# Kernel tuning notes

Measured on AMD Instinct MI355X. Metric: run time of the kernel, lower is better.

The kernel has to match this reference:

```python
import jax
import jax.numpy as jnp
from jax import lax

D_MODEL = 1024
BATCH = 16
SEQ = 256
DEPTH = 4
DEC_BATCH = 2
DEC_SEQ = 1024
PAST_LEN = 256

GRID_W = 64
EPS = 1e-6
QBLOCK = 128
ROPE_BASE = 10000.0
H_A = 8
NOPE_DIM = 64
ROPE_DIM = 32
V_DIM = 64
QK_DIM = NOPE_DIM + ROPE_DIM
Q_RANK = 256
KV_RANK = 128
W_A = H_A * V_DIM
H_B = 4
DH_B = 128
W_B = H_B * DH_B
CHUNK = 64
W_C = 512
CONV_W = 3
H_D = 8
DH_D = 64
W_D = H_D * DH_D
WIN_R = 8
WIN_C = 16
EVEN_SPLITS = (Q_RANK, KV_RANK, ROPE_DIM, W_A, W_B, W_B, W_B, 2 * H_B, 2 * H_B, W_B, W_B)
EVEN_IN = Q_RANK + KV_RANK + ROPE_DIM + W_A + 5 * W_B + 4 * H_B
ODD_SPLITS = (W_C, W_C, W_C, W_C, W_D, W_D, W_D, W_D)
ODD_IN = 4 * W_C + 4 * W_D


def rms_norm(x, g):
    xf = x.astype(jnp.float32)
    y = xf * lax.rsqrt(jnp.mean(xf * xf, axis=-1, keepdims=True) + EPS)
    return (y * g.astype(jnp.float32)).astype(x.dtype)


def split_cols(u, sizes):
    out, start = [], 0
    for sz in sizes:
        out.append(u[..., start:start + sz])
        start += sz
    return out


def modulation(cond, w, b):
    mod = jax.nn.silu(cond) @ w + b
    shift, scale, gate = jnp.split(mod[:, None, :], 3, axis=-1)
    return shift, scale, gate


def _rotate_half(x, ang):
    cos = jnp.cos(ang)[None, :, None, :].astype(x.dtype)
    sin = jnp.sin(ang)[None, :, None, :].astype(x.dtype)
    x1, x2 = jnp.split(x, 2, axis=-1)
    return jnp.concatenate([x1 * cos - x2 * sin, x1 * sin + x2 * cos], axis=-1)


def axial_rope(x):
    n_tok = x.shape[1]
    t = jnp.arange(n_tok)
    row = (t // GRID_W).astype(jnp.float32)
    col = (t % GRID_W).astype(jnp.float32)
    nf = ROPE_DIM // 4
    inv = ROPE_BASE ** (-jnp.arange(nf, dtype=jnp.float32) / nf)
    xr, xc = jnp.split(x, 2, axis=-1)
    return jnp.concatenate([_rotate_half(xr, row[:, None] * inv), _rotate_half(xc, col[:, None] * inv)], axis=-1)


def rope_tail(x):
    return jnp.concatenate([x[..., :NOPE_DIM], axial_rope(x[..., NOPE_DIM:])], axis=-1)


def block_attention(q, k, v):
    b, sq, h, d = q.shape
    nb = sq // QBLOCK
    scale = d ** -0.5
    qb = jnp.moveaxis(q.reshape(b, nb, QBLOCK, h, d), 1, 0)

    def one_block(qblk):
        s = jnp.einsum('bqhd,bkhd->bhqk', qblk, k, preferred_element_type=jnp.float32) * scale
        p = jax.nn.softmax(s, axis=-1).astype(v.dtype)
        return jnp.einsum('bhqk,bkhd->bqhd', p, v)

    out = lax.map(one_block, qb)
    return jnp.moveaxis(out, 0, 1).reshape(b, sq, h, v.shape[-1])


def mla_keys_values(ckv, kpe, w_kv_b, k_norm):
    b, s, _ = ckv.shape
    kv = (ckv @ w_kv_b).reshape(b, s, H_A, NOPE_DIM + V_DIM)
    k_nope, v = kv[..., :NOPE_DIM], kv[..., NOPE_DIM:]
    k_pe = jnp.broadcast_to(kpe[:, :, None, :], (b, s, H_A, ROPE_DIM))
    k = rms_norm(jnp.concatenate([k_nope, k_pe], axis=-1), k_norm)
    return k, v


def mlstm_chunkwise(q, k, v, i_pre, f_pre, C0, n0, m0):
    b, s, h, d = q.shape
    nc = s // CHUNK

    def chunks(a):
        return jnp.moveaxis(a.reshape((b, nc, CHUNK) + a.shape[2:]), (1, 3), (0, 2))

    xs = (chunks(q), chunks(k * (d ** -0.5)), chunks(v), chunks(i_pre), chunks(jax.nn.log_sigmoid(f_pre)))
    tri = jnp.tril(jnp.ones((CHUNK, CHUNK), dtype=bool))

    def step(carry, inp):
        C, n, m = carry
        qc, kc, vc, ic, lf = inp
        cum = jnp.cumsum(lf, axis=-1)
        inter = cum + m[..., None]
        dmat = jnp.where(tri, cum[..., :, None] - cum[..., None, :] + ic[..., None, :], -jnp.inf)
        m_t = jnp.maximum(inter, jnp.max(dmat, axis=-1))
        w_inter = jnp.exp(inter - m_t)
        sc = jnp.einsum('bhtd,bhsd->bhts', qc, kc) * jnp.exp(dmat - m_t[..., None])
        num = w_inter[..., None] * jnp.einsum('bhtd,bhde->bhte', qc, C) + jnp.einsum('bhts,bhse->bhte', sc, vc)
        qn = w_inter * jnp.einsum('bhtd,bhd->bht', qc, n) + jnp.sum(sc, axis=-1)
        h_out = num / jnp.maximum(jnp.abs(qn), jnp.exp(-m_t))[..., None]
        cum_last = cum[..., -1]
        dec = cum_last[..., None] - cum + ic
        m_new = jnp.maximum(cum_last + m, jnp.max(dec, axis=-1))
        w_state = jnp.exp(cum_last + m - m_new)
        wk = jnp.exp(dec - m_new[..., None])
        C_new = w_state[..., None, None] * C + jnp.einsum('bhs,bhsd,bhse->bhde', wk, kc, vc)
        n_new = w_state[..., None] * n + jnp.einsum('bhs,bhsd->bhd', wk, kc)
        return (C_new, n_new, m_new), h_out

    final, hs = lax.scan(step, (C0, n0, m0), xs)
    h_seq = jnp.moveaxis(hs, (0, 2), (1, 3)).reshape(b, s, h, d)
    return final, h_seq


def mlstm_bidirectional(q, k, v, i_pre, f_pre, C0, n0, m0):
    dt = q.dtype
    q, k, v, i_pre, f_pre = (a.astype(jnp.float32) for a in (q, k, v, i_pre, f_pre))
    C0, n0, m0 = (a.astype(jnp.float32) for a in (C0, n0, m0))
    (Cf, nf, mf), h_f = mlstm_chunkwise(q, k, v, i_pre[:, :, 0], f_pre[:, :, 0], C0[:, 0], n0[:, 0], m0[:, 0])

    def flip(a):
        return jnp.flip(a, axis=1)

    (Cb, nb, mb), h_b = mlstm_chunkwise(flip(q), flip(k), flip(v), flip(i_pre[:, :, 1]), flip(f_pre[:, :, 1]),
                                        C0[:, 1], n0[:, 1], m0[:, 1])
    h = (h_f + flip(h_b)).astype(dt)
    return h, jnp.stack([Cf, Cb], axis=1), jnp.stack([nf, nb], axis=1), jnp.stack([mf, mb], axis=1)


def short_conv(u, w, bias):
    up = jnp.pad(u, ((0, 0), (1, 1), (0, 0)))
    return up[:, :-2] * w[0] + up[:, 1:-1] * w[1] + up[:, 2:] * w[2] + bias


def neighbourhood_attention(q, k, v, k_ctx, v_ctx, rpb):
    b, n, h, d = q.shape
    rows = n // GRID_W
    kr = min(WIN_R, rows)
    scale = d ** -0.5
    r = jnp.arange(rows)
    band = jnp.clip(r - kr // 2, 0, rows - kr)[:, None] + jnp.arange(kr)[None, :]
    col = jnp.arange(GRID_W)
    c0 = jnp.clip(col - WIN_C // 2, 0, GRID_W - WIN_C)
    col_ok = (col[None, :] >= c0[:, None]) & (col[None, :] < c0[:, None] + WIN_C)
    dr = band - r[:, None] + (WIN_R - 1)
    dc = jnp.clip(col[None, :] - col[:, None], -(WIN_C - 1), WIN_C - 1) + (WIN_C - 1)
    bias = rpb[:, dr[:, None, :, None], dc[None, :, None, :]].astype(jnp.float32)
    qg = q.reshape(b, rows, GRID_W, h, d)
    kg = k.reshape(b, rows, GRID_W, h, d)[:, band]
    vg = v.reshape(b, rows, GRID_W, h, d)[:, band].reshape(b, rows, kr * GRID_W, h, d)
    s_win = jnp.einsum('brqhd,brkwhd->bhrqkw', qg, kg, preferred_element_type=jnp.float32) * scale + bias[None]
    s_win = jnp.where(col_ok[None, None, None, :, None, :], s_win, -jnp.inf).reshape(b, h, rows, GRID_W, kr * GRID_W)
    s_ctx = jnp.einsum('brqhd,bkhd->bhrqk', qg, k_ctx, preferred_element_type=jnp.float32) * scale
    p = jax.nn.softmax(jnp.concatenate([s_win, s_ctx], axis=-1), axis=-1).astype(v.dtype)
    p_win, p_ctx = p[..., :kr * GRID_W], p[..., kr * GRID_W:]
    out = jnp.einsum('bhrqk,brkhd->brqhd', p_win, vg) + jnp.einsum('bhrqk,bkhd->brqhd', p_ctx, v_ctx)
    return out.reshape(b, n, h, d)


def even_mixer(h, lp, ctx=None):
    b, s, _ = h.shape
    qa, kva, kpe, g_a, q_m, k_m, v_m, i_m, f_m, o_m, g_m = split_cols(h @ lp['w_in'], EVEN_SPLITS)
    q = rms_norm((rms_norm(qa, lp['q_a_norm']) @ lp['w_q_b']).reshape(b, s, H_A, QK_DIM), lp['q_norm'])
    ckv = rms_norm(kva, lp['kv_a_norm'])
    k, v = mla_keys_values(ckv, kpe, lp['w_kv_b'], lp['k_norm'])
    i_pre = i_m.reshape(b, s, 2, H_B) + lp['b_i']
    f_pre = f_m.reshape(b, s, 2, H_B) + lp['b_f']
    if ctx is None:
        C0 = jnp.zeros((b, 2, H_B, DH_B, DH_B), jnp.float32)
        n0 = jnp.zeros((b, 2, H_B, DH_B), jnp.float32)
        m0 = jnp.zeros((b, 2, H_B), jnp.float32)
    else:
        ckv_c, kpe_c, C0, n0, m0 = ctx
        q, k = rope_tail(q), rope_tail(k)
        k_c, v_c = mla_keys_values(ckv_c, kpe_c, lp['w_kv_b'], lp['k_norm'])
        k = jnp.concatenate([k_c, k], axis=1)
        v = jnp.concatenate([v_c, v], axis=1)
    att = block_attention(q, k, v).reshape(b, s, W_A) * jax.nn.silu(g_a)
    hm, C_fin, n_fin, m_fin = mlstm_bidirectional(
        q_m.reshape(b, s, H_B, DH_B), k_m.reshape(b, s, H_B, DH_B), v_m.reshape(b, s, H_B, DH_B),
        i_pre, f_pre, C0, n0, m0)
    hm = rms_norm(hm, lp['h_norm'].reshape(H_B, DH_B)).reshape(b, s, W_B)
    hm = hm * jax.nn.sigmoid(o_m) * jax.nn.silu(g_m)
    out = jnp.concatenate([att, hm], axis=-1) @ lp['w_out']
    return out, (ckv, kpe, C_fin.astype(h.dtype), n_fin.astype(h.dtype), m_fin.astype(h.dtype))


def odd_mixer(h, lp, ctx=None):
    b, s, _ = h.shape
    xc, bc, cc, g_c, q_d, k_d, v_d, g_d = split_cols(h @ lp['w_in'], ODD_SPLITS)
    conv_out = bc * short_conv(cc * xc, lp['conv_w'], lp['conv_b']) * jax.nn.silu(g_c)
    q = rms_norm(q_d.reshape(b, s, H_D, DH_D), lp['q_norm'])
    k = rms_norm(k_d.reshape(b, s, H_D, DH_D), lp['k_norm'])
    v = v_d.reshape(b, s, H_D, DH_D)
    if ctx is None:
        na = block_attention(q, k, v)
    else:
        k_c, v_c = ctx
        na = neighbourhood_attention(q, k, v, k_c, v_c, lp['rpb'])
    na = na.reshape(b, s, W_D) * jax.nn.silu(g_d)
    out = jnp.concatenate([conv_out, na], axis=-1) @ lp['w_out']
    return out, (k, v)


def setup_inputs(seed: int = 0) -> dict:
    key = jax.random.key(seed)
    keys = jax.random.split(key, 48)
    ks = iter([keys[i] for i in range(48)])

    def nrm(shape, scale=1.0):
        return scale * jax.random.normal(next(ks), shape, jnp.float32)

    def gain(shape):
        return 1.0 + nrm(shape, 0.05)

    ne = (DEPTH + 1) // 2
    no = DEPTH // 2
    D = D_MODEL
    return {
        'x_prompt': nrm((BATCH, SEQ, D)),
        'x_sample': nrm((DEC_BATCH, DEC_SEQ, D)),
        'c': nrm((DEC_BATCH, D)),
        'cache_mla_ckv': nrm((DEC_BATCH, ne, PAST_LEN, KV_RANK)),
        'cache_mla_kpe': nrm((DEC_BATCH, ne, PAST_LEN, ROPE_DIM)),
        'state_mlstm_C': nrm((DEC_BATCH, ne, 2, H_B, DH_B, DH_B), 0.05),
        'state_mlstm_n': nrm((DEC_BATCH, ne, 2, H_B, DH_B), 0.05),
        'state_mlstm_m': 2.0 + nrm((DEC_BATCH, ne, 2, H_B), 0.5),
        'cache_na_k': nrm((DEC_BATCH, no, PAST_LEN, H_D, DH_D)),
        'cache_na_v': nrm((DEC_BATCH, no, PAST_LEN, H_D, DH_D)),
# ... rest of the reference not shown
```

## Files before the change

kernel.hip:

```cpp
#include <hip/hip_runtime.h>
#include <cstdio>
#include <cstdint>
#include <math.h>

#define GAS __attribute__((address_space(1)))
#define LAS __attribute__((address_space(3)))
typedef unsigned short bf16;
typedef unsigned v4u __attribute__((ext_vector_type(4)));
typedef unsigned v2u __attribute__((ext_vector_type(2)));
typedef float f32x4 __attribute__((ext_vector_type(4)));
typedef float f32x2 __attribute__((ext_vector_type(2)));
typedef float f32x16 __attribute__((ext_vector_type(16)));
typedef short bf16x8 __attribute__((ext_vector_type(8)));
typedef __bf16 bh8 __attribute__((ext_vector_type(8)));
typedef __bf16 bh2 __attribute__((ext_vector_type(2)));
typedef GAS unsigned gu32;
#define RLX_AGENT __ATOMIC_RELAXED, __HIP_MEMORY_SCOPE_AGENT
#define LDS_WAIT() asm volatile("s_waitcnt lgkmcnt(0)" ::: "memory")
#define VM_WAIT() asm volatile("s_waitcnt vmcnt(0)" ::: "memory")

constexpr int DM = 1024, NP = 4096, NS = 2048, NT = 6144;
constexpr int UE = 3584, UO = 4096;
constexpr float EPS = 1e-6f;
constexpr int CE_QA = 0, CE_KVA = 256, CE_GA = 384, CE_QM = 896, CE_KM = 1408, CE_VM = 1920, CE_OM = 2432, CE_GM = 2944, CE_KPE = 3456;
// ... 14 lines not shown
constexpr size_t WS_C0T = 45 * MiB;
constexpr size_t WS_H = 47 * MiB;
constexpr size_t WS_U = 59 * MiB;
constexpr size_t WS_Z = 107 * MiB;
constexpr size_t WS_GATES = 119 * MiB;
constexpr size_t WS_Q = 120 * MiB;
constexpr size_t WS_KM = 129 * MiB;
constexpr size_t WS_VTM = 139 * MiB;
constexpr size_t WS_VTO = 146 * MiB;
constexpr size_t WS_LT = 152 * MiB;
constexpr size_t WS_NL = 200 * MiB;
constexpr size_t WS_CTB = 201 * MiB;
constexpr size_t WS_NPV = 225 * MiB;
constexpr size_t WS_MPV = 226 * MiB;
constexpr size_t WS_KFO = 227 * MiB;
constexpr int KROWS = 6656;

__device__ __forceinline__ unsigned pk2(float lo, float hi) { f32x2 v = {lo, hi}; bh2 b = __builtin_convertvector(v, bh2); return __builtin_bit_cast(unsigned, b); }
__device__ __forceinline__ float bf2f(unsigned u16) { return __builtin_bit_cast(float, u16 << 16); }
__device__ __forceinline__ float bflo(unsigned u) { return __builtin_bit_cast(float, u << 16); }
__device__ __forceinline__ float bfhi(unsigned u) { return __builtin_bit_cast(float, u & 0xffff0000u); }
__device__ __forceinline__ float silu_f(float x) { return x / (1.f + __expf(-x)); }
__device__ __forceinline__ float sigmoid_f(float x) { return 1.f / (1.f + __expf(-x)); }
__device__ __forceinline__ float logsigmoid_f(float x) { return fminf(x, 0.f) - log1pf(expf(-fabsf(x))); }
__device__ __forceinline__ int cond_of_row(int r) { return r < NP ? 0 : 1 + ((r - NP) >> 10); }
__device__ __forceinline__ float wave_sum(float v) {
#pragma unroll
    for (int o = 1; o < 64; o <<= 1) v += __shfl_xor(v, o);
    return v;
}
// ... 37 lines not shown
    __host__ __device__ bool next(int i, Unit& u) const {
        const long L = (long)i * G + c; if (L >= nwg) return false;
        int wgid = (int)L; { const int q = nwg / NXCD, r = nwg % NXCD, xcd = wgid % NXCD, off = wgid / NXCD; wgid = (xcd < r ? xcd * (q + 1) : r * (q + 1) + (xcd - r) * q) + off; }
        const int nig = WGM * nN, gid = wgid / nig, fm = gid * WGM, gsz = (nM - fm) < WGM ? (nM - fm) : WGM;
        u.pm = fm + ((wgid % nig) % gsz); u.pn = (wgid % nig) / gsz; return true;
    }
    __device__ __forceinline__ void a_ready(const Unit&) const {}
    __device__ __forceinline__ void done(const Unit&) const {}
};

__device__ __forceinline__ int pg8_opaque(int x) { asm volatile("" : "+v"(x)); return x; }
__device__ __forceinline__ unsigned cvt_pk_bf16(float lo, float hi) { unsigned r; asm volatile("v_cvt_pk_bf16_f32 %0, %1, %2" : "=v"(r) : "v"(lo), "v"(hi)); return r; }

struct EpiU {
    static constexpr bool PERM = true, AFTER_DRAIN = false;
    bf16_t* U; int ldu; float* gates; bf16_t* vto; bf16_t* kfo;
    __device__ __forceinline__ void operator()(const f32x4 (&acc)[2][2][4][2], const Unit& u, int wr, int wc, int fr, int fq) const {
        const int row0 = u.pm * BMA + wr * WRA + fr, col0 = u.pn * BM + wc * 32 + 8 * fq;
        const bool dog = gates != nullptr && u.pn == 13 && wc == 1 && fq < 2;
        const bool dov = vto != nullptr && (u.pn == 12 || u.pn == 13);
        const bool dok = kfo != nullptr && (u.pn == 10 || u.pn == 11);
#pragma unroll
        for (int ai = 0; ai < 2; ++ai)
#pragma unroll
            for (int m = 0; m < MA; ++m) {
                const int row = row0 + ai * HA + m * 16;
#pragma unroll
                for (int bj = 0; bj < 2; ++bj) {
                    const f32x4 v0 = acc[ai][bj][m][0], v1 = acc[ai][bj][m][1];
                    const int col = col0 + bj * HALF;
                    u32x4 w; w.x = cvt_pk_bf16(v0[0], v0[1]); w.y = cvt_pk_bf16(v0[2], v0[3]); w.z = cvt_pk_bf16(v1[0], v1[1]); w.w = cvt_pk_bf16(v1[2], v1[3]);
                    *(u32x4*)(U + (size_t)row * ldu + col) = w;
                    if (bj == 1 && dog) { float* g = gates + (size_t)row * 16 + 8 * fq; *(f32x4*)g = v0; *(f32x4*)(g + 4) = v1; }
                    if (dok) { const int cc = col - 2560, hd = cc >> 6, d = cc & 63;
                        *(u32x4*)(kfo + ((size_t)((row >> 5) * 8 + hd) * 4 + (d >> 4)) * 512 + (((d >> 3) & 1) * 32 + (row & 31)) * 8) = w; }
                    if (dov) { const int cc = col - 3072, hd = cc >> 6, dv = cc & 63, t16 = row & 15;
                        bf16_t* vp = vto + ((size_t)((row >> 5) * 8 + hd) * 4 + (dv >> 5) * 2 + ((row >> 4) & 1)) * 512 + (((t16 >> 2) & 1) * 32 + (dv & 31)) * 8 + 4 * (t16 >> 3) + (t16 & 3);
                        vp[0] = (bf16_t)(w.x & 0xffffu); vp[8] = (bf16_t)(w.x >> 16); vp[16] = (bf16_t)(w.y & 0xffffu); vp[24] = (bf16_t)(w.y >> 16);
                        vp[32] = (bf16_t)(w.z & 0xffffu); vp[40] = (bf16_t)(w.z >> 16); vp[48] = (bf16_t)(w.w & 0xffffu); vp[56] = (bf16_t)(w.w >> 16);
                    }
                }
            }
    }
};

struct EpiY {
    static constexpr bool PERM = true, AFTER_DRAIN = false;
    float* Y; const float* ysp; const float* yss; const float* mod_l;
// ... 197 lines not shown
            else XB_SPIN(xb_ld(&bar[XB_TOPGEN]) == tg, bar);
            __builtin_amdgcn_fence(__ATOMIC_ACQUIRE, "agent");
            xb_add(&bar[XB_XGEN(b.x)], 1u);
            asm volatile("s_waitcnt vmcnt(0)" ::: "memory");
        } else {
            XB_SPIN(xb_ld(&bar[XB_XGEN(b.x)]) == gen, bar);
            __builtin_amdgcn_fence(__ATOMIC_ACQUIRE, "agent");
            asm volatile("s_waitcnt vmcnt(0)" ::: "memory");
        }
    }
    __syncthreads();
}

constexpr int NWAVES = 8, NTHR = 512;
constexpr int LDS_BYTES = 147456;
constexpr int MISC_OFF = 131072 + 320;
constexpr int CW_BAR = 4096;

struct Args {
    const float* in[32];
    float* out;
    unsigned char* ws;
    int ph_lo, ph_hi;
};

struct Ctx {
    LAS unsigned char* lds;
    unsigned char* ldsg;
    int tid, lane, wave, G, bid;
};

// ... 484 lines not shown
    const int g0 = 6 * kpart;
    KVf<4> fa, fb;
    const bf16 *kpa, *vpa, *kpb, *vpb; int rka, rkb, kca, kcb, bia, bib; bool wa, wb;
    na_block_ptrs(g0, rb, R0s, h, lane, KFO, VTO, kc, vc, kpa, vpa, rka, wa, kca, bia);
    load_kv<4>(fa, kpa, vpa);
#pragma unroll 1
    for (int g = 0; g < 6; g += 2) {
        na_block_ptrs(g0 + g + 1, rb, R0s, h, lane, KFO, VTO, kc, vc, kpb, vpb, rkb, wb, kcb, bib);
        load_kv<4>(fb, kpb, vpb);
        attn_compute<4>(st, qa, fa, rk + rka, hh, wa, kca, rb + bia - rr + 7, cq, c0, rpbs);
        if (g + 2 < 6) { na_block_ptrs(g0 + g + 2, rb, R0s, h, lane, KFO, VTO, kc, vc, kpa, vpa, rka, wa, kca, bia); load_kv<4>(fa, kpa, vpa); }
        attn_compute<4>(st, qa, fb, rk + rkb, hh, wb, kcb, rb + bib - rr + 7, cq, c0, rpbs);
    }
    attn_merge_store<4>(st, part, w, lane, U + (size_t)row * UO + CO_GD + h * 64, Z + (size_t)row * DM + 512 + h * 64);
}
__device__ __forceinline__ float scan_incl_sum(float v, int lane) {
#pragma unroll
    for (int o = 1; o < 64; o <<= 1) { const float t = __shfl_up(v, o); if (lane >= o) v += t; }
    return v;
}
__device__ __forceinline__ float scan_incl_max(float v, int lane) {
#pragma unroll
    for (int o = 1; o < 64; o <<= 1) { const float t = __shfl_up(v, o); if (lane >= o) v = fmaxf(v, t); }
    return v;
}
__device__ __forceinline__ float scan_incl_max_rev(float v, int lane) {
#pragma unroll
    for (int o = 1; o < 64; o <<= 1) { const float t = __shfl_down(v, o); if (lane + o < 64) v = fmaxf(v, t); }
    return v;
}
// ... 4 lines not shown
    for (int i = 0; i < 2; ++i) { const int c = wave * 2 + i;
        const v4u raw = *(const v4u*)(src + (size_t)lane * pitch + 8 * c);
        float x[8] = {bflo(raw.x), bfhi(raw.x), bflo(raw.y), bfhi(raw.y), bflo(raw.z), bfhi(raw.z), bflo(raw.w), bfhi(raw.w)};
        if (w0) { const float s0 = w0[lane] * KSC, s1 = w1[lane] * KSC;
#pragma unroll
            for (int e = 0; e < 8; ++e) { d0[(8 * c + e) * 72 + lane] = (bf16)(pk2(x[e] * s0, 0.f) & 0xffffu); d1[(8 * c + e) * 72 + lane] = (bf16)(pk2(x[e] * s1, 0.f) & 0xffffu); }
        } else {
            const unsigned rr[4] = {raw.x, raw.y, raw.z, raw.w};
#pragma unroll
            for (int e = 0; e < 8; ++e) d0[(8 * c + e) * 72 + lane] = (bf16)((rr[e >> 1] >> (16 * (e & 1))) & 0xffffu);
        }
    }
}

__device__ __forceinline__ void unit_mlstm_L(const Args& a, const Ctx& X, int j, int h, int gc) {
    const bf16* U = (const bf16*)(a.ws + WS_U); const float* GT = (const float*)(a.ws + WS_GATES);
    float* AG = (float*)(a.ws + WS_AG); float* LT = (float*)(a.ws + WS_LT); float* NL = (float*)(a.ws + WS_NL);
    float* wgt = (float*)X.ldsg;
    bf16* KwT = (bf16*)(X.ldsg + 1024);
    bf16* VT = (bf16*)(X.ldsg + 1024 + 36864);
    const int tid = opaque_v(X.tid), lane = tid & 63, w = opaque_s(X.wave), r = lane & 31, hh = lane >> 5, R0 = gc * 64;
    if (w < 2) { const int dir = w; const int row = R0 + lane;
        const float lf = logsigmoid_f(GT[(size_t)row * 16 + 8 + dir * 4 + h] + a.in[22][j * 8 + dir * 4 + h]);
        const float ii = GT[(size_t)row * 16 + dir * 4 + h] + a.in[21][j * 8 + dir * 4 + h];
        const float P = scan_incl_sum(lf, lane); const float T = __shfl(P, 63);
        const float dec = (dir == 0 ? (T - P) : (P - lf)) + ii;
        const float am = wave_max(dec);
        wgt[dir * 64 + lane] = expf(dec - am);
        if (lane == 0) { AG[((dir * 4 + h) * 96 + gc) * 2] = am; AG[((dir * 4 + h) * 96 + gc) * 2 + 1] = T; }
    }
    __syncthreads();
    stage_T(U + (size_t)R0 * UE + CE_KM + h * 128, UE, KwT, wgt, KwT + 128 * 72, wgt + 64, w, lane);
    stage_T(U + (size_t)R0 * UE + CE_VM + h * 128, UE, VT, nullptr, nullptr, nullptr, w, lane);
    __syncthreads();
    { const int dir = w >> 2, db = w & 3; const size_t ub = (size_t)((dir * 4 + h) * 96 + gc);
      bh8 bfr[4];
#pragma unroll
      for (int ks = 0; ks < 4; ++ks) bfr[ks] = ld16(KwT + dir * 128 * 72 + (32 * db + r) * 72 + 16 * ks + 8 * hh);
#pragma unroll
      for (int eb = 0; eb < 4; ++eb) { f32x16 acc;
#pragma unroll
          for (int i = 0; i < 16; ++i) acc[i] = 0.f;
#pragma unroll
          for (int ks = 0; ks < 4; ++ks) acc = mfma32(ld16(VT + (32 * eb + r) * 72 + 16 * ks + 8 * hh), bfr[ks], acc);
          float* dst = LT + ub * 16384 + 32 * db + r;
#pragma unroll
          for (int i = 0; i < 16; ++i) dst[(32 * eb + crow(i, hh)) * 128] = acc[i]; }
      if (tid < 256) { const int dr = tid >> 7, d = tid & 127; const bf16* p = KwT + dr * 128 * 72 + d * 72; float s = 0.f;
#pragma unroll 8
          for (int q = 0; q < 64; ++q) s += bf2f(p[q]);
          NL[(size_t)((dr * 4 + h) * 96 + gc) * 128 + d] = s; } }
    __syncthreads();
}

template <int NC, int NV>
__device__ __forceinline__ void scan_body(const Args& a, int j, int tid, int dir, int h, int gc0, int sl, int initmat  , long outsb  ) {
    const float* AG = (const float*)(a.ws + WS_AG); const float* LT = (const float*)(a.ws + WS_LT); const float* NL = (const float*)(a.ws + WS_NL);
    bf16* CTB = (bf16*)(a.ws + WS_CTB); float* NPV = (float*)(a.ws + WS_NPV); float* MPV = (float*)(a.ws + WS_MPV);
    const size_t ub0 = (size_t)((dir * 4 + h) * 96 + gc0);
    const int e0 = sl * (NV * 2048) + tid * 4;
    f32x4 Lv[NC][NV]; float nl[NC];
    const bool don = tid < 128 && sl == 0;
#pragma unroll
    for (int c = 0; c < NC; ++c) {
#pragma unroll
// ... 25 lines not shown
        for (int i = 0; i < NV; ++i) { const int idx = e0 + 2048 * i, e = idx >> 7, d = idx & 127; float* o = a.out + O_C + (size_t)outsb * 16384 + e;
            o[(d + 0) * 128] = Cs[i].x; o[(d + 1) * 128] = Cs[i].y; o[(d + 2) * 128] = Cs[i].z; o[(d + 3) * 128] = Cs[i].w; }
        if (don) a.out[O_N + (size_t)outsb * 128 + tid] = ns;
        if (tid == 0 && sl == 0) a.out[O_M + outsb] = m;
    }
}
__device__ __forceinline__ void unit_mlstm_scan(const Args& a, const Ctx& X, int j, int s) {
    const int tid = opaque_v(X.tid);
    if (s < 256) { const int sl = s & 1, q = s >> 1, b = q >> 3, h = (q >> 1) & 3, dir = q & 1;
        scan_body<4, 4>(a, j, tid, dir, h, 4 * b, sl, -1, (long)((b * 2 + j) * 2 + dir) * 4 + h); }
    else { const int v = s - 256, sl = v & 7, q = v >> 3, bs = q >> 3, h = (q >> 1) & 3, dir = q & 1;
        scan_body<16, 1>(a, j, tid, dir, h, 64 + 16 * bs, sl, ((bs * 2 + j) * 2 + dir) * 4 + h, -1); }
}

__device__ __forceinline__ void unit_mlstm_out(const Args& a, const Ctx& X, int j, int h, int gc) {
    const bf16* U = (const bf16*)(a.ws + WS_U); const float* GT = (const float*)(a.ws + WS_GATES);
    const bf16* CTB = (const bf16*)(a.ws + WS_CTB); const float* NPV = (const float*)(a.ws + WS_NPV); const float* MPV = (const float*)(a.ws + WS_MPV);
    bf16* Z = (bf16*)(a.ws + WS_Z);
    unsigned char* L = X.ldsg;
    bf16* Qs = (bf16*)L; bf16* Ks = (bf16*)(L + 17408); bf16* VT = (bf16*)(L + 34816); bf16* CT = (bf16*)(L + 53248);
    float* ctm = (float*)(L + 122880); float* bb = ctm + 128; float* wint = bb + 128; float* emt = wint + 128;
    float* nprev = emt + 128;
    float* ssq = nprev + 256;
    const int tid = opaque_v(X.tid), lane = tid & 63, w = opaque_s(X.wave), r = lane & 31, hh = lane >> 5, R0 = gc * 64;
#pragma unroll
    for (int i = 0; i < 2; ++i) { const int q = tid + 512 * i, row = q >> 4, cc = q & 15;
        *(v4u*)(Qs + row * 136 + 8 * cc) = *(const v4u*)(U + (size_t)(R0 + row) * UE + CE_QM + h * 128 + 8 * cc);
        *(v4u*)(Ks + row * 136 + 8 * cc) = *(const v4u*)(U + (size_t)(R0 + row) * UE + CE_KM + h * 128 + 8 * cc); }
#pragma unroll
    for (int dir = 0; dir < 2; ++dir) { const size_t ub = (size_t)((dir * 4 + h) * 96 + gc);
#pragma unroll
        for (int i = 0; i < 4; ++i) { const int q = tid + 512 * i, e = q >> 4, cc = q & 15;
            *(v4u*)(CT + dir * 128 * 136 + e * 136 + 8 * cc) = *(const v4u*)(CTB + ub * 16384 + e * 128 + 8 * cc); } }
    if (tid < 256) nprev[tid] = NPV[(size_t)(((tid >> 7) * 4 + h) * 96 + gc) * 128 + (tid & 127)];
    stage_T(U + (size_t)R0 * UE + CE_VM + h * 128, UE, VT, nullptr, nullptr, nullptr, w, lane);
    if (w < 2) { const int dir = w; const int row = R0 + lane;
        const float lf = logsigmoid_f(GT[(size_t)row * 16 + 8 + dir * 4 + h] + a.in[22][j * 8 + dir * 4 + h]);
        const float ii = GT[(size_t)row * 16 + dir * 4 + h] + a.in[21][j * 8 + dir * 4 + h];
        const float P = scan_incl_sum(lf, lane); const float T = __shfl(P, 63);
        const float cum = dir == 0 ? P : (T - P + lf);
        const float bv = ii - cum;
        const float pm = dir == 0 ? scan_incl_max(bv, lane) : scan_incl_max_rev(bv, lane);
        const float mp = MPV[(size_t)((dir * 4 + h) * 96 + gc)];
        const float mt = cum + fmaxf(mp, pm);
        ctm[dir * 64 + lane] = cum - mt; bb[dir * 64 + lane] = bv; wint[dir * 64 + lane] = expf(cum + mp - mt); emt[dir * 64 + lane] = expf(-mt); }
    __syncthreads();
    const int tb = w & 1, eb = w >> 1, tau = 32 * tb + r;
    const bf16* qp = Qs + (32 * tb + r) * 136 + 8 * hh;
    f32x16 hsum;
#pragma unroll
    for (int i = 0; i < 16; ++i) hsum[i] = 0.f;
#pragma unroll 1
    for (int dir = 0; dir < 2; ++dir) {
        const bf16* CTd = CT + dir * 128 * 136; const float* npv = nprev + dir * 128;
        const float ct = ctm[dir * 64 + tau], wi = wint[dir * 64 + tau];
        f32x16 p[2]; float rs = 0.f, qd = 0.f;
#pragma unroll
        for (int i = 0; i < 16; ++i) { p[0][i] = 0.f; p[1][i] = 0.f; }
#pragma unroll 2
        for (int ks = 0; ks < 8; ++ks) { const bh8 q = ld16(qp + 16 * ks);
            p[0] = mfma32(ld16(Ks + r * 136 + 16 * ks + 8 * hh), q, p[0]);
            p[1] = mfma32(ld16(Ks + (32 + r) * 136 + 16 * ks + 8 * hh), q, p[1]);
            const v4u qq = __builtin_bit_cast(v4u, q); const float* np = npv + 16 * ks + 8 * hh;
            qd += bflo(qq.x) * np[0] + bfhi(qq.x) * np[1] + bflo(qq.y) * np[2] + bfhi(qq.y) * np[3] + bflo(qq.z) * np[4] + bfhi(qq.z) * np[5] + bflo(qq.w) * np[6] + bfhi(qq.w) * np[7]; }
#pragma unroll
        for (int sb = 0; sb < 2; ++sb) {
#pragma unroll
            for (int g = 0; g < 4; ++g) { const f32x4 b4 = *(const f32x4*)(bb + dir * 64 + 32 * sb + 8 * g + 4 * hh);
#pragma unroll
                for (int e = 0; e < 4; ++e) { const int sg = 32 * sb + 8 * g + 4 * hh + e; const bool ok = dir == 0 ? (sg <= tau) : (sg >= tau);
                    const float v = ok ? p[sb][4 * g + e] * KSC * __expf(ct + b4[e]) : 0.f; p[sb][4 * g + e] = v; rs += v; } }
        }
        rs += __shfl_xor(rs, 32);
        qd += __shfl_xor(qd, 32);
        const float qn = wi * qd + rs;
        f32x16 acc;
#pragma unroll
        for (int i = 0; i < 16; ++i) acc[i] = 0.f;
#pragma unroll 2
        for (int ks = 0; ks < 8; ++ks) acc = mfma32(ld16(CTd + (32 * eb + r) * 136 + 16 * ks + 8 * hh), ld16(qp + 16 * ks), acc);
#pragma unroll
        for (int i = 0; i < 16; ++i) acc[i] *= wi;
        const bf16* vp = VT + (32 * eb + r) * 72 + 4 * hh;
        acc = mfma32(ld2x8(vp, vp + 8), pfrag(p[0], 0), acc);
        acc = mfma32(ld2x8(vp + 16, vp + 24), pfrag(p[0], 1), acc);
        acc = mfma32(ld2x8(vp + 32, vp + 40), pfrag(p[1], 0), acc);
        acc = mfma32(ld2x8(vp + 48, vp + 56), pfrag(p[1], 1), acc);
        const float inv = 1.f / fmaxf(fabsf(qn), emt[dir * 64 + tau]);
#pragma unroll
        for (int i = 0; i < 16; ++i) hsum[i] += acc[i] * inv;
    }
    { float ss = 0.f;
#pragma unroll
      for (int i = 0; i < 16; ++i) ss += hsum[i] * hsum[i];
      ss += __shfl_xor(ss, 32);
      if (hh == 0) ssq[(tb * 4 + eb) * 32 + r] = ss; }
    __syncthreads();
    { const float tot = ssq[(tb * 4 + 0) * 32 + r] + ssq[(tb * 4 + 1) * 32 + r] + ssq[(tb * 4 + 2) * 32 + r] + ssq[(tb * 4 + 3) * 32 + r];
      const float rstd = rsqrtf(tot * (1.f / 128.f) + EPS);
      const int row = R0 + tau; const float* hn = a.in[23] + j * 512 + h * 128;
#pragma unroll
      for (int g = 0; g < 4; ++g) { const int e0 = 32 * eb + 8 * g + 4 * hh;
          const f32x4 gn = *(const f32x4*)(hn + e0);
          const v2u om = *(const v2u*)(U + (size_t)row * UE + CE_OM + h * 128 + e0), gm = *(const v2u*)(U + (size_t)row * UE + CE_GM + h * 128 + e0);
          st4bf(Z + (size_t)row * DM + 512 + h * 128 + e0,
                hsum[4 * g] * rstd * gn.x * sigmoid_f(bflo(om.x)) * silu_f(bflo(gm.x)), hsum[4 * g + 1] * rstd * gn.y * sigmoid_f(bfhi(om.x)) * silu_f(bfhi(gm.x)),
                hsum[4 * g + 2] * rstd * gn.z * sigmoid_f(bflo(om.y)) * silu_f(bflo(gm.y)), hsum[4 * g + 3] * rstd * gn.w * sigmoid_f(bfhi(om.y)) * silu_f(bfhi(gm.y))); } }
    __syncthreads();
}
__device__ __forceinline__ void unit_conv(const Args& a, const Ctx& X, int j, int t) {
    const bf16* U = (const bf16*)(a.ws + WS_U); bf16* Z = (bf16*)(a.ws + WS_Z);
    const int tid = opaque_v(X.tid), cg = (tid & 63) * 8, r0 = t * 32 + (tid >> 6) * 4;
    const int S = r0 < NP ? 256 : 1024; const int s0 = r0 < NP ? (r0 & 255) : ((r0 - NP) & 1023);
    v4u xc[6], cc[6], bc[4], gc[4];
#pragma unroll
    for (int i = 0; i < 6; ++i) { const int s = s0 - 1 + i; const bool ok = s >= 0 && s < S; const bf16* u = U + (size_t)(r0 - 1 + i) * UO;
        xc[i] = ok ? *(const v4u*)(u + CO_XC + cg) : (v4u){0u, 0u, 0u, 0u}; cc[i] = ok ? *(const v4u*)(u + CO_CC + cg) : (v4u){0u, 0u, 0u, 0u}; }
#pragma unroll
    for (int i = 0; i < 4; ++i) { const bf16* u = U + (size_t)(r0 + i) * UO; bc[i] = *(const v4u*)(u + CO_BC + cg); gc[i] = *(const v4u*)(u + CO_GC + cg); }
    float w0[8], w1[8], w2[8], cb[8];
#pragma unroll
    for (int q = 0; q < 2; ++q) { const f32x4 a0 = *(const f32x4*)(a.in[26] + j * 1536 + cg + 4 * q), a1 = *(const f32x4*)(a.in[26] + j * 1536 + 512 + cg + 4 * q),
// ... 44 lines not shown
#endif
#ifndef RU_OATT
#define RU_OATT 1
#endif
#ifndef RU_CONV
#define RU_CONV 1
#endif
#ifndef RU_SIDE
#define RU_SIDE 1
#endif
#define REPU(n, call) for (int rp_ = 0; rp_ < (n); ++rp_) { call; }
__device__ __forceinline__ void phase_gemm1(const Args& a, const Ctx& X, int l) {
    const int j = l >> 1; const bool even = (l & 1) == 0;
    pg8::Gemm g{(const bf16*)(a.ws + WS_H), even ? (const bf16*)(a.ws + WS_WTEV) + (size_t)j * 3584 * 1024 : (const bf16*)(a.ws + WS_WTOD) + (size_t)j * 4096 * 1024, NT, even ? UE : UO, DM};
    pg8::StaticOrder S; S.init(NT, even ? UE : UO, X.G, X.bid);
    pg8::EpiU E{(bf16*)(a.ws + WS_U), even ? UE : UO, even ? (float*)(a.ws + WS_GATES) : nullptr, even ? nullptr : (bf16*)(a.ws + WS_VTO), even ? nullptr : (bf16*)(a.ws + WS_KFO)};
    pg8::gemm_phase<pg8::EpiU, pg8::StaticOrder, true, true>(X.lds, g, S, E);
}
__device__ __forceinline__ void phase_gemm2(const Args& a, const Ctx& X, int l) {
    pg8::Gemm g{(const bf16*)(a.ws + WS_Z), (const bf16*)(a.ws + WS_WTOUT) + (size_t)l * 1024 * 1024, NT, DM, DM};
    pg8::StaticOrder S; S.init(NT, DM, X.G, X.bid);
    pg8::EpiY E{a.out, l == 0 ? a.in[0] : a.out, l == 0 ? a.in[1] : a.out + (size_t)NP * DM, (const float*)(a.ws + WS_MOD) + l * 3 * 3072};
    pg8::gemm_phase<pg8::EpiY, pg8::StaticOrder, true, true>(X.lds, g, S, E);
}
__device__ __forceinline__ void phase_e2(const Args& a, const Ctx& X, int j) {
    for (int u = X.bid; u < 584; u += X.G) {
        if (u < 96) REPU(RU_Q, unit_mla_q(a, X, j, u))
        else if (u < 192) REPU(RU_KV, unit_mla_kv(a, X, j, u - 96))
        else if (u < 200) unit_mla_kv(a, X, j, -1 - (u - 192));
        else { const int v = u - 200; REPU(RU_L, unit_mlstm_L(a, X, j, v / 96, v % 96)) }
    }
// ... 137 lines not shown
```

Before: 872.9 us.

## Pre-permute mLSTM V into MFMA fragment layout in GEMM epilogue and reuse gate scans

The first-projection GEMM epilogue now also writes the mLSTM value columns in an MFMA-fragment-ready layout (VFM). The mLSTM L and output units then load V fragments straight from global memory instead of transposing V through LDS. The L unit also precomputes the cumulative gate, bias and prefix-max scan into a GQ buffer, so the output unit no longer recomputes the scans. The output unit is restructured: loads are issued into registers early, Q fragments are hoisted, o/g gate values are staged in LDS, and the P·V MFMAs are interleaved with the score computation using sched barriers. The cost is extra epilogue stores, two more workspace buffers and higher register pressure.

```diff
diff --git a/kernel.hip b/kernel.hip
--- a/kernel.hip
+++ b/kernel.hip
@@ -52,6 +52,8 @@
 constexpr size_t WS_NPV = 225 * MiB;
 constexpr size_t WS_MPV = 226 * MiB;
 constexpr size_t WS_KFO = 227 * MiB;
+constexpr size_t WS_VFM = 234 * MiB;
+constexpr size_t WS_GQ = 241 * MiB;
 constexpr int KROWS = 6656;
 
 __device__ __forceinline__ unsigned pk2(float lo, float hi) { f32x2 v = {lo, hi}; bh2 b = __builtin_convertvector(v, bh2); return __builtin_bit_cast(unsigned, b); }
@@ -119,12 +121,13 @@
 
 struct EpiU {
     static constexpr bool PERM = true, AFTER_DRAIN = false;
-    bf16_t* U; int ldu; float* gates; bf16_t* vto; bf16_t* kfo;
+    bf16_t* U; int ldu; float* gates; bf16_t* vto; bf16_t* kfo; bf16_t* vfm;
     __device__ __forceinline__ void operator()(const f32x4 (&acc)[2][2][4][2], const Unit& u, int wr, int wc, int fr, int fq) const {
         const int row0 = u.pm * BMA + wr * WRA + fr, col0 = u.pn * BM + wc * 32 + 8 * fq;
         const bool dog = gates != nullptr && u.pn == 13 && wc == 1 && fq < 2;
         const bool dov = vto != nullptr && (u.pn == 12 || u.pn == 13);
         const bool dok = kfo != nullptr && (u.pn == 10 || u.pn == 11);
+        const bool dom = vfm != nullptr && u.pn >= 7 && u.pn <= 9;
 #pragma unroll
         for (int ai = 0; ai < 2; ++ai)
 #pragma unroll
@@ -137,6 +140,11 @@
                     u32x4 w; w.x = cvt_pk_bf16(v0[0], v0[1]); w.y = cvt_pk_bf16(v0[2], v0[3]); w.z = cvt_pk_bf16(v1[0], v1[1]); w.w = cvt_pk_bf16(v1[2], v1[3]);
                     *(u32x4*)(U + (size_t)row * ldu + col) = w;
                     if (bj == 1 && dog) { float* g = gates + (size_t)row * 16 + 8 * fq; *(f32x4*)g = v0; *(f32x4*)(g + 4) = v1; }
+                    if (dom && col >= 1920 && col < 2432) { const int cc = col - 1920, hd = cc >> 7, ev = cc & 127, t16 = row & 15;
+                        bf16_t* vp = vfm + ((size_t)((row >> 5) * 4 + hd) * 8 + (ev >> 5) * 2 + ((row >> 4) & 1)) * 512 + (((t16 >> 2) & 1) * 32 + (ev & 31)) * 8 + 4 * (t16 >> 3) + (t16 & 3);
+                        vp[0] = (bf16_t)(w.x & 0xffffu); vp[8] = (bf16_t)(w.x >> 16); vp[16] = (bf16_t)(w.y & 0xffffu); vp[24] = (bf16_t)(w.y >> 16);
+                        vp[32] = (bf16_t)(w.z & 0xffffu); vp[40] = (bf16_t)(w.z >> 16); vp[48] = (bf16_t)(w.w & 0xffffu); vp[56] = (bf16_t)(w.w >> 16);
+                    }
                     if (dok) { const int cc = col - 2560, hd = cc >> 6, d = cc & 63;
                         *(u32x4*)(kfo + ((size_t)((row >> 5) * 8 + hd) * 4 + (d >> 4)) * 512 + (((d >> 3) & 1) * 32 + (row & 31)) * 8) = w; }
                     if (dov) { const int cc = col - 3072, hd = cc >> 6, dv = cc & 63, t16 = row & 15;
@@ -364,7 +372,7 @@
 
 constexpr int NWAVES = 8, NTHR = 512;
 constexpr int LDS_BYTES = 147456;
-constexpr int MISC_OFF = 131072 + 320;
+constexpr int MISC_OFF = 147456 - 256;
 constexpr int CW_BAR = 4096;
 
 struct Args {
@@ -879,6 +887,15 @@
     }
     attn_merge_store<4>(st, part, w, lane, U + (size_t)row * UO + CO_GD + h * 64, Z + (size_t)row * DM + 512 + h * 64);
 }
+#ifndef RU_OUT_A
+#define RU_OUT_A 1
+#endif
+#ifndef RU_OUT_B
+#define RU_OUT_B 1
+#endif
+#ifndef RU_OUT_C
+#define RU_OUT_C 1
+#endif
 __device__ __forceinline__ float scan_incl_sum(float v, int lane) {
 #pragma unroll
     for (int o = 1; o < 64; o <<= 1) { const float t = __shfl_up(v, o); if (lane >= o) v += t; }
@@ -913,41 +930,55 @@
 }
 
 __device__ __forceinline__ void unit_mlstm_L(const Args& a, const Ctx& X, int j, int h, int gc) {
-    const bf16* U = (const bf16*)(a.ws + WS_U); const float* GT = (const float*)(a.ws + WS_GATES);
-    float* AG = (float*)(a.ws + WS_AG); float* LT = (float*)(a.ws + WS_LT); float* NL = (float*)(a.ws + WS_NL);
+    const bf16* U = (const bf16*)(a.ws + WS_U); const float* GT = (const float*)(a.ws + WS_GATES); const bf16* VFM = (const bf16*)(a.ws + WS_VFM);
+    float* AG = (float*)(a.ws + WS_AG); float* LT = (float*)(a.ws + WS_LT); float* NL = (float*)(a.ws + WS_NL); float* GQ = (float*)(a.ws + WS_GQ);
     float* wgt = (float*)X.ldsg;
     bf16* KwT = (bf16*)(X.ldsg + 1024);
-    bf16* VT = (bf16*)(X.ldsg + 1024 + 36864);
     const int tid = opaque_v(X.tid), lane = tid & 63, w = opaque_s(X.wave), r = lane & 31, hh = lane >> 5, R0 = gc * 64;
+    v4u kraw[2];
+#pragma unroll
+    for (int i = 0; i < 2; ++i) kraw[i] = *(const v4u*)(U + (size_t)(R0 + lane) * UE + CE_KM + h * 128 + 8 * (w * 2 + i));
+    bh8 vf[4][4];
+#pragma unroll
+    for (int eb = 0; eb < 4; ++eb)
+#pragma unroll
+        for (int q = 0; q < 4; ++q) vf[eb][q] = ld16(VFM + ((size_t)(((2 * gc + (q >> 1)) * 4 + h) * 8 + eb * 2 + (q & 1))) * 512 + lane * 8);
     if (w < 2) { const int dir = w; const int row = R0 + lane;
         const float lf = logsigmoid_f(GT[(size_t)row * 16 + 8 + dir * 4 + h] + a.in[22][j * 8 + dir * 4 + h]);
         const float ii = GT[(size_t)row * 16 + dir * 4 + h] + a.in[21][j * 8 + dir * 4 + h];
         const float P = scan_incl_sum(lf, lane); const float T = __shfl(P, 63);
         const float dec = (dir == 0 ? (T - P) : (P - lf)) + ii;
         const float am = wave_max(dec);
-        wgt[dir * 64 + lane] = expf(dec - am);
+        wgt[dir * 64 + lane] = expf(dec - am) * KSC;
         if (lane == 0) { AG[((dir * 4 + h) * 96 + gc) * 2] = am; AG[((dir * 4 + h) * 96 + gc) * 2 + 1] = T; }
-    }
-    __syncthreads();
-    stage_T(U + (size_t)R0 * UE + CE_KM + h * 128, UE, KwT, wgt, KwT + 128 * 72, wgt + 64, w, lane);
-    stage_T(U + (size_t)R0 * UE + CE_VM + h * 128, UE, VT, nullptr, nullptr, nullptr, w, lane);
+        const float cum = dir == 0 ? P : (T - P + lf), bv = ii - cum;
+        const float pm = dir == 0 ? scan_incl_max(bv, lane) : scan_incl_max_rev(bv, lane);
+        *(f32x4*)(GQ + ((size_t)(dir * 4 + h) * NT + row) * 4) = (f32x4){cum, bv, pm, 0.f};
+    }
+    __syncthreads();
+#pragma unroll
+    for (int i = 0; i < 2; ++i) { const int c = w * 2 + i; const unsigned rr[4] = {kraw[i].x, kraw[i].y, kraw[i].z, kraw[i].w};
+        const float s0 = wgt[lane], s1 = wgt[64 + lane];
+#pragma unroll
+        for (int e = 0; e < 8; ++e) { const float x = (e & 1) ? bfhi(rr[e >> 1]) : bflo(rr[e >> 1]);
+            KwT[(8 * c + e) * 72 + lane] = (bf16)(pk2(x * s0, 0.f) & 0xffffu); KwT[128 * 72 + (8 * c + e) * 72 + lane] = (bf16)(pk2(x * s1, 0.f) & 0xffffu); } }
     __syncthreads();
     { const int dir = w >> 2, db = w & 3; const size_t ub = (size_t)((dir * 4 + h) * 96 + gc);
       bh8 bfr[4];
 #pragma unroll
-      for (int ks = 0; ks < 4; ++ks) bfr[ks] = ld16(KwT + dir * 128 * 72 + (32 * db + r) * 72 + 16 * ks + 8 * hh);
+      for (int q = 0; q < 4; ++q) { const bf16* kp = KwT + dir * 128 * 72 + (32 * db + r) * 72 + 16 * q + 4 * hh; bfr[q] = ld2x8(kp, kp + 8); }
 #pragma unroll
       for (int eb = 0; eb < 4; ++eb) { f32x16 acc;
 #pragma unroll
           for (int i = 0; i < 16; ++i) acc[i] = 0.f;
 #pragma unroll
-          for (int ks = 0; ks < 4; ++ks) acc = mfma32(ld16(VT + (32 * eb + r) * 72 + 16 * ks + 8 * hh), bfr[ks], acc);
+          for (int q = 0; q < 4; ++q) acc = mfma32(vf[eb][q], bfr[q], acc);
           float* dst = LT + ub * 16384 + 32 * db + r;
 #pragma unroll
           for (int i = 0; i < 16; ++i) dst[(32 * eb + crow(i, hh)) * 128] = acc[i]; }
       if (tid < 256) { const int dr = tid >> 7, d = tid & 127; const bf16* p = KwT + dr * 128 * 72 + d * 72; float s = 0.f;
-#pragma unroll 8
-          for (int q = 0; q < 64; ++q) s += bf2f(p[q]);
+#pragma unroll
+          for (int q = 0; q < 8; ++q) { const v4u x = *(const v4u*)(p + 8 * q); s += (bflo(x.x) + bfhi(x.x)) + (bflo(x.y) + bfhi(x.y)) + (bflo(x.z) + bfhi(x.z)) + (bflo(x.w) + bfhi(x.w)); }
           NL[(size_t)((dr * 4 + h) * 96 + gc) * 128 + d] = s; } }
     __syncthreads();
 }
@@ -1003,81 +1034,104 @@
 }
 
 __device__ __forceinline__ void unit_mlstm_out(const Args& a, const Ctx& X, int j, int h, int gc) {
-    const bf16* U = (const bf16*)(a.ws + WS_U); const float* GT = (const float*)(a.ws + WS_GATES);
+    const bf16* U = (const bf16*)(a.ws + WS_U);
     const bf16* CTB = (const bf16*)(a.ws + WS_CTB); const float* NPV = (const float*)(a.ws + WS_NPV); const float* MPV = (const float*)(a.ws + WS_MPV);
     bf16* Z = (bf16*)(a.ws + WS_Z);
     unsigned char* L = X.ldsg;
-    bf16* Qs = (bf16*)L; bf16* Ks = (bf16*)(L + 17408); bf16* VT = (bf16*)(L + 34816); bf16* CT = (bf16*)(L + 53248);
-    float* ctm = (float*)(L + 122880); float* bb = ctm + 128; float* wint = bb + 128; float* emt = wint + 128;
+    bf16* Qs = (bf16*)L; bf16* Ks = (bf16*)(L + 17408); bf16* CT = (bf16*)(L + 34816);
+    float* ctm = (float*)(L + 137216); float* bb = ctm + 128; float* wint = bb + 128; float* emt = wint + 128;
     float* nprev = emt + 128;
     float* ssq = nprev + 256;
     const int tid = opaque_v(X.tid), lane = tid & 63, w = opaque_s(X.wave), r = lane & 31, hh = lane >> 5, R0 = gc * 64;
+    const int tb = w & 1, eb = w >> 1, tau = 32 * tb + r;
+    v4u qraw[2], kraw[2], craw[4];
 #pragma unroll
     for (int i = 0; i < 2; ++i) { const int q = tid + 512 * i, row = q >> 4, cc = q & 15;
-        *(v4u*)(Qs + row * 136 + 8 * cc) = *(const v4u*)(U + (size_t)(R0 + row) * UE + CE_QM + h * 128 + 8 * cc);
-        *(v4u*)(Ks + row * 136 + 8 * cc) = *(const v4u*)(U + (size_t)(R0 + row) * UE + CE_KM + h * 128 + 8 * cc); }
-#pragma unroll
-    for (int dir = 0; dir < 2; ++dir) { const size_t ub = (size_t)((dir * 4 + h) * 96 + gc);
-#pragma unroll
-        for (int i = 0; i < 4; ++i) { const int q = tid + 512 * i, e = q >> 4, cc = q & 15;
-            *(v4u*)(CT + dir * 128 * 136 + e * 136 + 8 * cc) = *(const v4u*)(CTB + ub * 16384 + e * 128 + 8 * cc); } }
-    if (tid < 256) nprev[tid] = NPV[(size_t)(((tid >> 7) * 4 + h) * 96 + gc) * 128 + (tid & 127)];
-    stage_T(U + (size_t)R0 * UE + CE_VM + h * 128, UE, VT, nullptr, nullptr, nullptr, w, lane);
-    if (w < 2) { const int dir = w; const int row = R0 + lane;
-        const float lf = logsigmoid_f(GT[(size_t)row * 16 + 8 + dir * 4 + h] + a.in[22][j * 8 + dir * 4 + h]);
-        const float ii = GT[(size_t)row * 16 + dir * 4 + h] + a.in[21][j * 8 + dir * 4 + h];
-        const float P = scan_incl_sum(lf, lane); const float T = __shfl(P, 63);
-        const float cum = dir == 0 ? P : (T - P + lf);
-        const float bv = ii - cum;
-        const float pm = dir == 0 ? scan_incl_max(bv, lane) : scan_incl_max_rev(bv, lane);
-        const float mp = MPV[(size_t)((dir * 4 + h) * 96 + gc)];
+        qraw[i] = *(const v4u*)(U + (size_t)(R0 + row) * UE + CE_QM + h * 128 + 8 * cc);
+        kraw[i] = *(const v4u*)(U + (size_t)(R0 + row) * UE + CE_KM + h * 128 + 8 * cc); }
+#pragma unroll
+    for (int i = 0; i < 4; ++i) { const int q = tid + 512 * i, e = q >> 4, cc = q & 15; craw[i] = *(const v4u*)(CTB + (size_t)((0 * 4 + h) * 96 + gc) * 16384 + e * 128 + 8 * cc); }
+    const float npr = tid < 256 ? NPV[(size_t)(((tid >> 7) * 4 + h) * 96 + gc) * 128 + (tid & 127)] : 0.f;
+    bh8 vf[4];
+#pragma unroll
+    for (int q = 0; q < 4; ++q) vf[q] = ld16((const bf16*)(a.ws + WS_VFM) + ((size_t)(((2 * gc + (q >> 1)) * 4 + h) * 8 + eb * 2 + (q & 1))) * 512 + lane * 8);
+    f32x4 gq = (f32x4){0.f, 0.f, 0.f, 0.f}; float mp = 0.f;
+    if (w < 2) { gq = *(const f32x4*)((const float*)(a.ws + WS_GQ) + ((size_t)(w * 4 + h) * NT + R0 + lane) * 4); mp = MPV[(size_t)((w * 4 + h) * 96 + gc)]; }
+    { const int row = R0 + tau; v2u* og = (v2u*)(L + 104448) + tid * 8;
+#pragma unroll
+      for (int g = 0; g < 4; ++g) { const int e0 = 32 * eb + 8 * g + 4 * hh;
+          og[g] = *(const v2u*)(U + (size_t)row * UE + CE_OM + h * 128 + e0); og[4 + g] = *(const v2u*)(U + (size_t)row * UE + CE_GM + h * 128 + e0); } }
+#pragma unroll
+    for (int i = 0; i < 2; ++i) { const int q = tid + 512 * i, row = q >> 4, cc = q & 15;
+        *(v4u*)(Qs + row * 136 + 8 * cc) = qraw[i]; *(v4u*)(Ks + row * 136 + 8 * cc) = kraw[i]; }
+#pragma unroll
+    for (int i = 0; i < 4; ++i) { const int q = tid + 512 * i, e = q >> 4, cc = q & 15; *(v4u*)(CT + e * 136 + 8 * cc) = craw[i];
+        craw[i] = *(const v4u*)(CTB + (size_t)((1 * 4 + h) * 96 + gc) * 16384 + e * 128 + 8 * cc); }
+#pragma unroll
+    for (int i = 0; i < 4; ++i) { const int q = tid + 512 * i, e = q >> 4, cc = q & 15; *(v4u*)(CT + 128 * 136 + e * 136 + 8 * cc) = craw[i]; }
+    if (tid < 256) nprev[tid] = npr;
+    if (w < 2) { const int dir = w; const float cum = gq.x, bv = gq.y, pm = gq.z;
         const float mt = cum + fmaxf(mp, pm);
         ctm[dir * 64 + lane] = cum - mt; bb[dir * 64 + lane] = bv; wint[dir * 64 + lane] = expf(cum + mp - mt); emt[dir * 64 + lane] = expf(-mt); }
     __syncthreads();
-    const int tb = w & 1, eb = w >> 1, tau = 32 * tb + r;
     const bf16* qp = Qs + (32 * tb + r) * 136 + 8 * hh;
+    bh8 qf[8];
+#pragma unroll
+    for (int ks = 0; ks < 8; ++ks) qf[ks] = ld16(qp + 16 * ks);
     f32x16 hsum;
+    for (int rpb_ = 0; rpb_ < RU_OUT_B; ++rpb_) {
 #pragma unroll
     for (int i = 0; i < 16; ++i) hsum[i] = 0.f;
 #pragma unroll 1
     for (int dir = 0; dir < 2; ++dir) {
+        const int sgn = 1 - 2 * dir;
         const bf16* CTd = CT + dir * 128 * 136; const float* npv = nprev + dir * 128;
         const float ct = ctm[dir * 64 + tau], wi = wint[dir * 64 + tau];
-        f32x16 p[2]; float rs = 0.f, qd = 0.f;
-#pragma unroll
-        for (int i = 0; i < 16; ++i) { p[0][i] = 0.f; p[1][i] = 0.f; }
-#pragma unroll 2
-        for (int ks = 0; ks < 8; ++ks) { const bh8 q = ld16(qp + 16 * ks);
-            p[0] = mfma32(ld16(Ks + r * 136 + 16 * ks + 8 * hh), q, p[0]);
-            p[1] = mfma32(ld16(Ks + (32 + r) * 136 + 16 * ks + 8 * hh), q, p[1]);
-            const v4u qq = __builtin_bit_cast(v4u, q); const float* np = npv + 16 * ks + 8 * hh;
-            qd += bflo(qq.x) * np[0] + bfhi(qq.x) * np[1] + bflo(qq.y) * np[2] + bfhi(qq.y) * np[3] + bflo(qq.z) * np[4] + bfhi(qq.z) * np[5] + bflo(qq.w) * np[6] + bfhi(qq.w) * np[7]; }
+        float rs = 0.f, qd = 0.f;
+        f32x16 accv;
+#pragma unroll
+        for (int i = 0; i < 16; ++i) accv[i] = 0.f;
 #pragma unroll
         for (int sb = 0; sb < 2; ++sb) {
+            bh8 kf[8]; f32x16 ps;
+#pragma unroll
+            for (int ks = 0; ks < 8; ++ks) kf[ks] = ld16(Ks + (32 * sb + r) * 136 + 16 * ks + 8 * hh);
+#pragma unroll
+            for (int i = 0; i < 16; ++i) ps[i] = 0.f;
+#pragma unroll
+            for (int ks = 0; ks < 8; ++ks) ps = mfma32(kf[ks], qf[ks], ps);
 #pragma unroll
             for (int g = 0; g < 4; ++g) { const f32x4 b4 = *(const f32x4*)(bb + dir * 64 + 32 * sb + 8 * g + 4 * hh);
 #pragma unroll
-                for (int e = 0; e < 4; ++e) { const int sg = 32 * sb + 8 * g + 4 * hh + e; const bool ok = dir == 0 ? (sg <= tau) : (sg >= tau);
-                    const float v = ok ? p[sb][4 * g + e] * KSC * __expf(ct + b4[e]) : 0.f; p[sb][4 * g + e] = v; rs += v; } }
+                for (int e = 0; e < 4; ++e) { const int dd = (32 * sb + 8 * g + 4 * hh + e - tau) * sgn; const bool ok = dd <= 0;
+                    const float v = ok ? ps[4 * g + e] * KSC * __expf(ct + b4[e]) : 0.f; ps[4 * g + e] = v; rs += v; } }
+            accv = mfma32(vf[2 * sb], pfrag(ps, 0), accv);
+            accv = mfma32(vf[2 * sb + 1], pfrag(ps, 1), accv);
+            __builtin_amdgcn_sched_barrier(0);
         }
         rs += __shfl_xor(rs, 32);
+#pragma unroll
+        for (int ks = 0; ks < 8; ++ks) { const v4u qq = __builtin_bit_cast(v4u, qf[ks]); const f32x4 n0 = *(const f32x4*)(npv + 16 * ks + 8 * hh), n1 = *(const f32x4*)(npv + 16 * ks + 8 * hh + 4);
+            qd += bflo(qq.x) * n0.x + bfhi(qq.x) * n0.y + bflo(qq.y) * n0.z + bfhi(qq.y) * n0.w + bflo(qq.z) * n1.x + bfhi(qq.z) * n1.y + bflo(qq.w) * n1.z + bfhi(qq.w) * n1.w;
+            if ((ks & 1) == 1) __builtin_amdgcn_sched_barrier(0); }
         qd += __shfl_xor(qd, 32);
+        __builtin_amdgcn_sched_barrier(0);
+        bh8 cf[8];
+#pragma unroll
+        for (int ks = 0; ks < 8; ++ks) cf[ks] = ld16(CTd + (32 * eb + r) * 136 + 16 * ks + 8 * hh);
         const float qn = wi * qd + rs;
         f32x16 acc;
 #pragma unroll
         for (int i = 0; i < 16; ++i) acc[i] = 0.f;
-#pragma unroll 2
-        for (int ks = 0; ks < 8; ++ks) acc = mfma32(ld16(CTd + (32 * eb + r) * 136 + 16 * ks + 8 * hh), ld16(qp + 16 * ks), acc);
-#pragma unroll
-        for (int i = 0; i < 16; ++i) acc[i] *= wi;
-        const bf16* vp = VT + (32 * eb + r) * 72 + 4 * hh;
-        acc = mfma32(ld2x8(vp, vp + 8), pfrag(p[0], 0), acc);
-        acc = mfma32(ld2x8(vp + 16, vp + 24), pfrag(p[0], 1), acc);
-        acc = mfma32(ld2x8(vp + 32, vp + 40), pfrag(p[1], 0), acc);
-        acc = mfma32(ld2x8(vp + 48, vp + 56), pfrag(p[1], 1), acc);
+#pragma unroll
+        for (int ks = 0; ks < 8; ++ks) acc = mfma32(cf[ks], qf[ks], acc);
+#pragma unroll
+        for (int i = 0; i < 16; ++i) acc[i] = acc[i] * wi + accv[i];
         const float inv = 1.f / fmaxf(fabsf(qn), emt[dir * 64 + tau]);
 #pragma unroll
         for (int i = 0; i < 16; ++i) hsum[i] += acc[i] * inv;
+        __builtin_amdgcn_sched_barrier(0);
+    }
     }
     { float ss = 0.f;
 #pragma unroll
@@ -1085,16 +1139,16 @@
       ss += __shfl_xor(ss, 32);
       if (hh == 0) ssq[(tb * 4 + eb) * 32 + r] = ss; }
     __syncthreads();
-    { const float tot = ssq[(tb * 4 + 0) * 32 + r] + ssq[(tb * 4 + 1) * 32 + r] + ssq[(tb * 4 + 2) * 32 + r] + ssq[(tb * 4 + 3) * 32 + r];
+    { const int tid2 = opaque_v(tid), lane2 = tid2 & 63, w2 = opaque_s(w), r2 = lane2 & 31, hh2 = lane2 >> 5, tb2 = w2 & 1, eb2 = w2 >> 1, tau2 = 32 * tb2 + r2;
+    { const float tot = ssq[(tb2 * 4 + 0) * 32 + r2] + ssq[(tb2 * 4 + 1) * 32 + r2] + ssq[(tb2 * 4 + 2) * 32 + r2] + ssq[(tb2 * 4 + 3) * 32 + r2];
       const float rstd = rsqrtf(tot * (1.f / 128.f) + EPS);
-      const int row = R0 + tau; const float* hn = a.in[23] + j * 512 + h * 128;
-#pragma unroll
-      for (int g = 0; g < 4; ++g) { const int e0 = 32 * eb + 8 * g + 4 * hh;
-          const f32x4 gn = *(const f32x4*)(hn + e0);
-          const v2u om = *(const v2u*)(U + (size_t)row * UE + CE_OM + h * 128 + e0), gm = *(const v2u*)(U + (size_t)row * UE + CE_GM + h * 128 + e0);
+      const int row = R0 + tau2; const float* hn = a.in[23] + j * 512 + h * 128;
+#pragma unroll
+      for (int g = 0; g < 4; ++g) { const int e0 = 32 * eb2 + 8 * g + 4 * hh2; const f32x4 gn = *(const f32x4*)(hn + e0); const v2u om = ((const v2u*)(L + 104448))[tid2 * 8 + g], gm = ((const v2u*)(L + 104448))[tid2 * 8 + 4 + g];
           st4bf(Z + (size_t)row * DM + 512 + h * 128 + e0,
                 hsum[4 * g] * rstd * gn.x * sigmoid_f(bflo(om.x)) * silu_f(bflo(gm.x)), hsum[4 * g + 1] * rstd * gn.y * sigmoid_f(bfhi(om.x)) * silu_f(bfhi(gm.x)),
                 hsum[4 * g + 2] * rstd * gn.z * sigmoid_f(bflo(om.y)) * silu_f(bflo(gm.y)), hsum[4 * g + 3] * rstd * gn.w * sigmoid_f(bfhi(om.y)) * silu_f(bfhi(gm.y))); } }
+    }
     __syncthreads();
 }
 __device__ __forceinline__ void unit_conv(const Args& a, const Ctx& X, int j, int t) {
@@ -1169,7 +1223,7 @@
     const int j = l >> 1; const bool even = (l & 1) == 0;
     pg8::Gemm g{(const bf16*)(a.ws + WS_H), even ? (const bf16*)(a.ws + WS_WTEV) + (size_t)j * 3584 * 1024 : (const bf16*)(a.ws + WS_WTOD) + (size_t)j * 4096 * 1024, NT, even ? UE : UO, DM};
     pg8::StaticOrder S; S.init(NT, even ? UE : UO, X.G, X.bid);
-    pg8::EpiU E{(bf16*)(a.ws + WS_U), even ? UE : UO, even ? (float*)(a.ws + WS_GATES) : nullptr, even ? nullptr : (bf16*)(a.ws + WS_VTO), even ? nullptr : (bf16*)(a.ws + WS_KFO)};
+    pg8::EpiU E{(bf16*)(a.ws + WS_U), even ? UE : UO, even ? (float*)(a.ws + WS_GATES) : nullptr, even ? nullptr : (bf16*)(a.ws + WS_VTO), even ? nullptr : (bf16*)(a.ws + WS_KFO), even ? (bf16*)(a.ws + WS_VFM) : nullptr};
     pg8::gemm_phase<pg8::EpiU, pg8::StaticOrder, true, true>(X.lds, g, S, E);
 }
 __device__ __forceinline__ void phase_gemm2(const Args& a, const Ctx& X, int l) {
```

After: 861.5 us. No clear change (-1.3%).
